# Performance work log

Measured on AMD Instinct MI355X. Metric: run time of the kernel, lower is better.

Reference implementation:

```python
import math
import jax, jax.numpy as jnp
from jax import lax
import numpy as np

D_MODEL = 2048
BATCH = 1
SEQ = 16384
DEPTH = 2

EPS = 1e-6
D_MIX = D_MODEL
GDN_HEADS = 8
GDN_DK = 128
GDN_DV = 128
GDN_CONV = 4
GDN_CHUNK = 64
MLA_HEADS = 4
MLA_Q_RANK = 448
MLA_KV_RANK = 128
MLA_NOPE = 128
MLA_ROPE = 64
MLA_DV = 128
MLA_BLOCK = 128
ROPE_THETA = 10000.0
SWA_HEADS = 8
SWA_KV_HEADS = 2
SWA_DH = 64
SWA_WINDOW = 128
D_FF = 5632
FFN_CONV = 3

GDN_QK = GDN_HEADS * GDN_DK
GDN_V = GDN_HEADS * GDN_DV
MLA_OUT = MLA_HEADS * MLA_DV
SWA_OUT = SWA_HEADS * SWA_DH
SWA_KV = SWA_KV_HEADS * SWA_DH
IN_SIZES = (GDN_QK, GDN_QK, GDN_V, GDN_V, GDN_HEADS, GDN_HEADS,
            MLA_Q_RANK, MLA_KV_RANK, MLA_ROPE,
            SWA_OUT, SWA_KV, SWA_KV)
D_IN = int(sum(IN_SIZES))
IN_SPLITS = tuple(int(s) for s in np.cumsum(IN_SIZES)[:-1])
N_MOD = 6


def rmsnorm(x, w):
    xf = x.astype(jnp.float32)
    y = xf * lax.rsqrt(jnp.mean(xf * xf, axis=-1, keepdims=True) + EPS)
    return (y * w.astype(jnp.float32)).astype(x.dtype)


def l2norm(x):
    xf = x.astype(jnp.float32)
    return xf * lax.rsqrt(jnp.sum(xf * xf, axis=-1, keepdims=True) + EPS)


def causal_dwconv(x, w):
    K = w.shape[0]
    S = x.shape[1]
    xp = jnp.pad(x, ((0, 0), (K - 1, 0), (0, 0)))
    return sum(xp[:, j:j + S] * w[j] for j in range(K))


def rope(x, positions):
    half = x.shape[-1] // 2
    inv = ROPE_THETA ** (-jnp.arange(half, dtype=jnp.float32) / half)
    ang = positions.astype(jnp.float32)[..., None, None] * inv
    cos, sin = jnp.cos(ang), jnp.sin(ang)
    xf = x.astype(jnp.float32)
    x1, x2 = xf[..., :half], xf[..., half:]
    return jnp.concatenate([x1 * cos - x2 * sin, x2 * cos + x1 * sin], axis=-1).astype(x.dtype)


def alibi_slopes(n):
    return 2.0 ** (-8.0 * (jnp.arange(n, dtype=jnp.float32) + 1.0) / n)


def gated_delta_rule_chunked(q, k, v, g, beta):
    B, S, H, DK = q.shape
    DV = v.shape[-1]
    C = GDN_CHUNK
    N = S // C

    def chunks(t):
        t = t.astype(jnp.float32).reshape((B, N, C, H) + t.shape[3:])
        return jnp.moveaxis(t, 3, 1)

    q = chunks(q) * (DK ** -0.5)
    k = chunks(k)
    v = chunks(v)
    beta = chunks(beta)
    gc = jnp.cumsum(chunks(g), axis=-1)
    incl = jnp.tril(jnp.ones((C, C), bool))
    strict = jnp.tril(jnp.ones((C, C), bool), -1)
    diff = gc[..., :, None] - gc[..., None, :]
    decay = jnp.where(incl, jnp.exp(jnp.where(incl, diff, 0.0)), 0.0)
    k_beta = k * beta[..., None]
    kk = jnp.einsum('bhnid,bhnjd->bhnij', k_beta, k)
    a_mat = jnp.eye(C, dtype=jnp.float32) + jnp.where(strict, kk * decay, 0.0)
    u = lax.linalg.triangular_solve(a_mat, v * beta[..., None], left_side=True, lower=True,
                                    unit_diagonal=True)
    w = lax.linalg.triangular_solve(a_mat, k_beta * jnp.exp(gc)[..., None], left_side=True,
                                    lower=True, unit_diagonal=True)
    qk = jnp.einsum('bhnid,bhnjd->bhnij', q, k) * decay
    q_dec = q * jnp.exp(gc)[..., None]
    k_tail = k * jnp.exp(gc[..., -1:] - gc)[..., None]
    g_tot = jnp.exp(gc[..., -1])
    xs = tuple(jnp.moveaxis(t, 2, 0) for t in (u, w, qk, q_dec, k_tail, g_tot))

    def step(state, inp):
        u_n, w_n, qk_n, qd_n, kt_n, gt_n = inp
        v_new = u_n - jnp.einsum('bhck,bhkv->bhcv', w_n, state)
        o_n = (jnp.einsum('bhck,bhkv->bhcv', qd_n, state)
               + jnp.einsum('bhij,bhjv->bhiv', qk_n, v_new))
        state = state * gt_n[..., None, None] + jnp.einsum('bhck,bhcv->bhkv', kt_n, v_new)
        return state, o_n

    s0 = jnp.zeros((B, H, DK, DV), jnp.float32)
    _, o = lax.scan(step, s0, xs)
    return o.transpose(1, 0, 3, 2, 4).reshape(B, S, H, DV)


def gdn_mixer(q, k, v, z, a, b, conv_w, a_log, dt_bias, norm_w):
    B, S, _ = q.shape
    qkv = jax.nn.silu(causal_dwconv(jnp.concatenate([q, k, v], axis=-1), conv_w))
    q, k, v = jnp.split(qkv, (GDN_QK, 2 * GDN_QK), axis=-1)
    q = l2norm(q.reshape(B, S, GDN_HEADS, GDN_DK))
    k = l2norm(k.reshape(B, S, GDN_HEADS, GDN_DK))
    v = v.reshape(B, S, GDN_HEADS, GDN_DV)
    g = -jnp.exp(a_log.astype(jnp.float32)) * jax.nn.softplus(
        a.astype(jnp.float32) + dt_bias.astype(jnp.float32))
    beta = jax.nn.sigmoid(b.astype(jnp.float32))
    o = gated_delta_rule_chunked(q, k, v, g, beta)
    o = rmsnorm(o, norm_w) * jax.nn.silu(z.astype(jnp.float32).reshape(B, S, GDN_HEADS, GDN_DV))
    return o.reshape(B, S, GDN_V).astype(z.dtype)


def mla_mixer(c_q, c_kv, k_rope_raw, positions, q_norm_w, w_uq, kv_norm_w, w_ukv):
    B, S, _ = c_q.shape
    H = MLA_HEADS
    dqk = MLA_NOPE + MLA_ROPE
    q = (rmsnorm(c_q, q_norm_w) @ w_uq).reshape(B, S, H, dqk)
    q = jnp.concatenate([q[..., :MLA_NOPE], rope(q[..., MLA_NOPE:], positions)], axis=-1)
    q = q * (dqk ** -0.5)
    kv = (rmsnorm(c_kv, kv_norm_w) @ w_ukv).reshape(B, S, H, MLA_NOPE + MLA_DV)
    k_nope, v = kv[..., :MLA_NOPE], kv[..., MLA_NOPE:]
    k_pe = rope(k_rope_raw[:, :, None, :], positions)
    k = jnp.concatenate([k_nope, jnp.broadcast_to(k_pe, (B, S, H, MLA_ROPE))], axis=-1)
    nb = S // MLA_BLOCK
    q_blocks = q.reshape(B, nb, MLA_BLOCK, H, dqk).transpose(1, 0, 2, 3, 4)
    key_idx = jnp.arange(S)

    def block(args):
        qb, n = args
        s = jnp.einsum('bqhd,bkhd->bhqk', qb, k).astype(jnp.float32)
        q_idx = n * MLA_BLOCK + jnp.arange(MLA_BLOCK)
        s = jnp.where(key_idx[None, :] <= q_idx[:, None], s, -jnp.inf)
        p = jax.nn.softmax(s, axis=-1).astype(v.dtype)
        return jnp.einsum('bhqk,bkhd->bqhd', p, v)

    out = lax.map(block, (q_blocks, jnp.arange(nb)))
    return out.transpose(1, 0, 2, 3, 4).reshape(B, S, MLA_OUT)


def swa_mixer(q, k, v, sinks):
    B, S, _ = q.shape
    W = SWA_WINDOW
    nb = S // W
    G = SWA_HEADS // SWA_KV_HEADS
    qb = q.reshape(B, nb, W, SWA_KV_HEADS, G, SWA_DH)
    kb = k.reshape(B, nb, W, SWA_KV_HEADS, SWA_DH)
    vb = v.reshape(B, nb, W, SWA_KV_HEADS, SWA_DH)

    def with_prev(t):
        prev = jnp.concatenate([jnp.zeros_like(t[:, :1]), t[:, :-1]], axis=1)
        return jnp.concatenate([prev, t], axis=2)

    kk, vv = with_prev(kb), with_prev(vb)
    s = jnp.einsum('bnqhgd,bnkhd->bnhgqk', qb, kk).astype(jnp.float32) * (SWA_DH ** -0.5)
    qi = jnp.arange(W)[:, None]
    kj = jnp.arange(2 * W)[None, :]
    dist = (qi + W - kj).astype(jnp.float32)
    key_pos = jnp.arange(nb)[:, None] * W - W + kj
    valid = ((dist >= 0) & (dist < W))[None] & (key_pos >= 0)[:, None, :]
    slopes = alibi_slopes(SWA_HEADS).reshape(SWA_KV_HEADS, G)
    s = s - slopes[:, :, None, None] * dist
    s = jnp.where(valid[None, :, None, None], s, -jnp.inf)
    sink = jnp.broadcast_to(sinks.astype(jnp.float32).reshape(SWA_KV_HEADS, G)[:, :, None, None],
                            s.shape[:-1] + (1,))
    p = jax.nn.softmax(jnp.concatenate([s, sink], axis=-1), axis=-1)[..., :-1]
    o = jnp.einsum('bnhgqk,bnkhd->bnqhgd', p.astype(v.dtype), vv)
    return o.reshape(B, S, SWA_OUT)


def setup_inputs(seed: int = 0) -> dict:
    key = jax.random.key(seed)
    ks = jax.random.split(key, 24)
    f32 = jnp.float32
    L = DEPTH

    def nrm(k, shape, scale):
        return jax.random.normal(k, shape, f32) * scale

    def gain(k, shape):
        return 1.0 + 0.05 * jax.random.normal(k, shape, f32)

    x = nrm(ks[0], (BATCH, SEQ, D_MODEL), 1.0)
    c = nrm(ks[1], (BATCH, D_MODEL), 1.0)
    start = jax.random.randint(ks[2], (BATCH, 1), 0, 1024, jnp.int32)
    positions = start + jnp.arange(SEQ, dtype=jnp.int32)[None, :]
    dt = jnp.exp(jax.random.uniform(ks[11], (L, GDN_HEADS), f32, math.log(1e-3), math.log(1e-1)))
    return {
        'x': x,
        'c': c,
        'positions': positions,
        'ada_w': nrm(ks[3], (L, D_MODEL, N_MOD * D_MODEL), 0.5 * D_MODEL ** -0.5),
        'ada_b': nrm(ks[4], (L, N_MOD * D_MODEL), 0.02),
        'mix_pre_norm': gain(ks[5], (L, D_MODEL)),
        'mix_post_norm': gain(ks[6], (L, D_MODEL)),
        'w_in': nrm(ks[7], (L, D_MODEL, D_IN), D_MODEL ** -0.5),
        'w_out': nrm(ks[8], (L, D_MIX, D_MODEL), D_MIX ** -0.5),
        'gdn_conv': nrm(ks[9], (L, GDN_CONV, 2 * GDN_QK + GDN_V), GDN_CONV ** -0.5),
        'gdn_a_log': jnp.log(jax.random.uniform(ks[10], (L, GDN_HEADS), f32, 1.0, 16.0)),
        'gdn_dt_bias': dt + jnp.log(-jnp.expm1(-dt)),
        'gdn_norm': gain(ks[12], (L, GDN_DV)),
        'mla_q_norm': gain(ks[13], (L, MLA_Q_RANK)),
        'mla_w_uq': nrm(ks[14], (L, MLA_Q_RANK, MLA_HEADS * (MLA_NOPE + MLA_ROPE)), MLA_Q_RANK ** -0.5),
        'mla_kv_norm': gain(ks[15], (L, MLA_KV_RANK)),
        'mla_w_ukv': nrm(ks[16], (L, MLA_KV_RANK, MLA_HEADS * (MLA_NOPE + MLA_DV)), MLA_KV_RANK ** -0.5),
        'swa_sinks': nrm(ks[17], (L, SWA_HEADS), 1.0),
        'ffn_pre_norm': gain(ks[18], (L, D_MODEL)),
        'ffn_post_norm': gain(ks[19], (L, D_MODEL)),
        'ffn_w_up': nrm(ks[20], (L, D_MODEL, 2 * D_FF), D_MODEL ** -0.5),
        'ffn_conv': nrm(ks[21], (L, FFN_CONV, 2 * D_FF), FFN_CONV ** -0.5),
        'ffn_conv_b': nrm(ks[22], (L, 2 * D_FF), 0.02),
        'ffn_w_down': nrm(ks[23], (L, D_FF, D_MODEL), D_FF ** -0.5),
    }


# ... rest of the reference not shown
```

## Files before the change

### kernel.hip

```cpp
#include <hip/hip_runtime.h>
#include <hip/hip_cooperative_groups.h>
#include <cstdio>
#include <cstdint>
namespace cg = cooperative_groups;

#define DI __device__ __forceinline__
typedef unsigned short bf16_t;
typedef short bf16x8 __attribute__((ext_vector_type(8)));
typedef float f32x2 __attribute__((ext_vector_type(2)));
typedef float f32x4 __attribute__((ext_vector_type(4)));
typedef float f32x16 __attribute__((ext_vector_type(16)));
typedef unsigned u32x2 __attribute__((ext_vector_type(2)));
typedef unsigned u32x4 __attribute__((ext_vector_type(4)));
typedef __bf16 bf2_t __attribute__((ext_vector_type(2)));

constexpr int S_ = 16384, D_ = 2048, DINP = 5632, DFF = 5632, DFF2 = 11264;
constexpr int NT = 512;
constexpr float EPS = 1e-6f;
constexpr float LOG2E = 1.4426950408889634f;

constexpr size_t OFF_CTRL = 0;
constexpr size_t OFF_MODP = 4096;
constexpr size_t OFF_XBAR = OFF_MODP + (size_t)2 * 16 * 12288 * 4;
constexpr size_t OFF_W = 2097152;
// ... 425 lines not shown
        rh[(i + 1) & 1] = sp[i + 1] * rp[(i + 1) * 128];
      }
      __builtin_amdgcn_sched_barrier(0);
      f32x2 acc = {rh[i & 1], 0.f};
#pragma unroll
      for (int p = 0; p < i / 2; ++p) { const f32x2 lp = (p & 1) ? (f32x2){CUR[p >> 1].z, CUR[p >> 1].w} : (f32x2){CUR[p >> 1].x, CUR[p >> 1].y}; acc = acc - lp * xx[p]; }
      if (i & 1) { const int j = i - 1; const float lj = ((j & 3) == 0) ? CUR[j >> 2].x : CUR[j >> 2].z; acc.x = fmaf(-lj, xx[j >> 1].x, acc.x); }
      const float xi = acc.x + acc.y;
      if (i & 1) xx[i >> 1].y = xi; else xx[i >> 1].x = xi;
      __builtin_amdgcn_sched_barrier(0);
    }
    float x[64];
#pragma unroll
    for (int p = 0; p < 32; ++p) { x[2 * p] = xx[p].x; x[2 * p + 1] = xx[p].y; }
    if (isu) {
#pragma unroll
      for (int i8 = 0; i8 < 8; ++i8) { u32x4 v = {pack2(x[8 * i8], x[8 * i8 + 1]), pack2(x[8 * i8 + 2], x[8 * i8 + 3]), pack2(x[8 * i8 + 4], x[8 * i8 + 5]), pack2(x[8 * i8 + 6], x[8 * i8 + 7])}; *(u32x4*)(Ut + cc * 64 + 8 * i8) = v; }
    } else {
      const int pp = 32 * (cc >> 5) + perm32(cc & 31);
#pragma unroll
      for (int i = 0; i < 64; ++i) Wp[i * 128 + pp] = f2bf(x[i]);
    }
  }
  __syncthreads();
}

DI bf16x8 pack_tiles(const f32x4& a, const f32x4& b) { return pack8(a.x, a.y, a.z, a.w, b.x, b.y, b.z, b.w); }
template <int CTRL> DI float dppf(float v) { return __int_as_float(__builtin_amdgcn_update_dpp(0, __float_as_int(v), CTRL, 0xf, 0xf, true)); }
DI float row16_sum(float v) { v += dppf<0xB1>(v); v += dppf<0x4E>(v); v += dppf<0x141>(v); v += dppf<0x140>(v); return v; }
constexpr size_t OFF_SSQP = OFF_GTOT + 8192;
static_assert(OFF_SSQP + (size_t)8 * S_ * 8 * 4 <= OFF_UT, "overlay3");
constexpr int SCAN_OPB = 62464;
constexpr int SCAN_SO = 2 * SCAN_OPB;
DI void gdn_scan_item(const Params& P, int l, int hh, int half, char* smem) {
  const int tid = opaque_tid(), lane = tid & 63, w = tid >> 6, l15 = lane & 15, q4 = lane >> 4;
  const size_t hb = (size_t)hh * 256;
  const bf16_t* Wp = (const bf16_t*)(P.ws + OFF_WP) + hb * 8192; const bf16_t* Qd = (const bf16_t*)(P.ws + OFF_QD) + hb * 8192;
  const bf16_t* Kt = (const bf16_t*)(P.ws + OFF_KT) + hb * 8192; const bf16_t* Zt = (const bf16_t*)(P.ws + OFF_ZT) + hb * 8192;
  const bf16_t* QK = (const bf16_t*)(P.ws + OFF_QK) + hb * 4096; const bf16_t* Ut = (const bf16_t*)(P.ws + OFF_UT) + hb * 8192;
  const float* gt = (const float*)(P.ws + OFF_GTOT) + hb;
  bf16_t* mixin = (bf16_t*)(P.ws + OFF_H);
  if (w >= 4) {
    const int lt = tid - 256, wl = w - 4;
    const int dvc = 64 * half + 16 * wl + l15; const float nw = P.gdn_norm[l * 128 + dvc];
    const int uoff = dvc * 64 + 4 * q4;
    float* ssqp = (float*)(P.ws + OFF_SSQP) + (size_t)(half * 4 + wl) * S_ * 8;
    const int g256 = (lt >> 4) * 128 + (lt & 15) * 8, l256 = (lt >> 4) * 272 + (lt & 15) * 16;
    const int g128 = (lt >> 3) * 64 + (lt & 7) * 8, l128 = (lt >> 3) * 144 + (lt & 7) * 16;
    u32x4 pw[4], pq[4], pk[4], pqk[2]; u32x2 zc[4], zn[4];
#pragma unroll
    for (int i = 0; i < 4; ++i) { pw[i] = *(const u32x4*)(Wp + g256 + i * 2048); pq[i] = *(const u32x4*)(Qd + g256 + i * 2048); pk[i] = *(const u32x4*)(Kt + g128 + i * 2048); }
#pragma unroll
    for (int i = 0; i < 2; ++i) pqk[i] = *(const u32x4*)(QK + g128 + i * 2048);
#pragma unroll
    for (int i = 0; i < 4; ++i) { *(u32x4*)(smem + l256 + i * 4352) = pw[i]; *(u32x4*)(smem + 17408 + l256 + i * 4352) = pq[i]; *(u32x4*)(smem + 34816 + l128 + i * 4608) = pk[i]; }
#pragma unroll
    for (int i = 0; i < 2; ++i) *(u32x4*)(smem + 53248 + l128 + i * 4608) = pqk[i];
#pragma unroll
    for (int i = 0; i < 4; ++i) { pw[i] = *(const u32x4*)(Wp + 8192 + g256 + i * 2048); pq[i] = *(const u32x4*)(Qd + 8192 + g256 + i * 2048); pk[i] = *(const u32x4*)(Kt + 8192 + g128 + i * 2048); }
#pragma unroll
    for (int i = 0; i < 2; ++i) pqk[i] = *(const u32x4*)(QK + 4096 + g128 + i * 2048);
#pragma unroll
    for (int it = 0; it < 4; ++it) { zc[it] = (u32x2){0u, 0u}; zn[it] = zc[it]; }
    __syncthreads();
#pragma unroll 1
    for (int n = 0; n <= 256; ++n) {
      if (n < 256) {
        char* nb = smem + ((n + 1) & 1) * SCAN_OPB;
        if (n + 1 < 256) {
#pragma unroll
          for (int i = 0; i < 4; ++i) { *(u32x4*)(nb + l256 + i * 4352) = pw[i]; *(u32x4*)(nb + 17408 + l256 + i * 4352) = pq[i]; *(u32x4*)(nb + 34816 + l128 + i * 4608) = pk[i]; }
#pragma unroll
          for (int i = 0; i < 2; ++i) *(u32x4*)(nb + 53248 + l128 + i * 4608) = pqk[i];
        }
        if (n + 2 < 256) { const size_t o8 = (size_t)(n + 2) * 8192, o4 = (size_t)(n + 2) * 4096;
#pragma unroll
          for (int i = 0; i < 4; ++i) { pw[i] = *(const u32x4*)(Wp + o8 + g256 + i * 2048); pq[i] = *(const u32x4*)(Qd + o8 + g256 + i * 2048); pk[i] = *(const u32x4*)(Kt + o8 + g128 + i * 2048); }
#pragma unroll
          for (int i = 0; i < 2; ++i) pqk[i] = *(const u32x4*)(QK + o4 + g128 + i * 2048); }
#pragma unroll
        for (int it = 0; it < 4; ++it) zn[it] = *(const u32x2*)(Zt + (size_t)n * 8192 + uoff + 16 * it);
      }
      if (n >= 1) {
        const int m = n - 1; const char* so = smem + SCAN_SO + (m & 1) * 16384 + (wl * 4) * 1024 + lane * 16;
#pragma unroll
        for (int it = 0; it < 4; ++it) {
          const f32x4 o = *(const f32x4*)(so + it * 1024);
          f32x4 ss = o * o;
          ss.x = row16_sum(ss.x); ss.y = row16_sum(ss.y); ss.z = row16_sum(ss.z); ss.w = row16_sum(ss.w);
          const int row = 64 * m + 16 * it + 4 * q4;
          if (l15 == 0) { float* sp = ssqp + (size_t)row * 8 + hh; sp[0] = ss.x; sp[8] = ss.y; sp[16] = ss.z; sp[24] = ss.w; }
          const float z0 = bflo(zc[it].x), z1 = bfhi(zc[it].x), z2 = bflo(zc[it].y), z3 = bfhi(zc[it].y);
          bf16_t* op = mixin + (size_t)row * 2048 + hh * 128 + dvc;
          op[0] = f2bf(o.x * nw * z0); op[2048] = f2bf(o.y * nw * z1); op[4096] = f2bf(o.z * nw * z2); op[6144] = f2bf(o.w * nw * z3);
        }
      }
#pragma unroll
      for (int it = 0; it < 4; ++it) zc[it] = zn[it];
      if (n < 256) __syncthreads();
    }
  } else {
    const int dvc = 64 * half + 16 * w + l15;
    const int uoff = dvc * 64 + 4 * q4;
    f32x4 St[8];
#pragma unroll
    for (int t = 0; t < 8; ++t) St[t] = (f32x4){0.f, 0.f, 0.f, 0.f};
    u32x2 uc[4], un[4]; float gcur, gn = 0.f;
#pragma unroll
    for (int it = 0; it < 4; ++it) { uc[it] = *(const u32x2*)(Ut + uoff + 16 * it); un[it] = uc[it]; }
    gcur = gt[0];
    __syncthreads();
#pragma unroll 2
    for (int n = 0; n < 256; ++n) {
      const char* cb = smem + (n & 1) * SCAN_OPB;
      const char* sWp = cb; const char* sQd = cb + 17408; const char* sKt = cb + 34816; const char* sQK = cb + 53248;
      if (n + 1 < 256) { const size_t o8 = (size_t)(n + 1) * 8192;
#pragma unroll
        for (int it = 0; it < 4; ++it) un[it] = *(const u32x2*)(Ut + o8 + uoff + 16 * it);
        gn = gt[n + 1]; }
      bf16x8 sb[4];
#pragma unroll
      for (int ks = 0; ks < 4; ++ks) sb[ks] = pack_tiles(St[2 * ks], St[2 * ks + 1]);
      f32x4 wsv[4], qs[4];
#pragma unroll
      for (int it = 0; it < 4; ++it) { wsv[it] = (f32x4){0.f, 0.f, 0.f, 0.f}; qs[it] = (f32x4){0.f, 0.f, 0.f, 0.f}; }
#pragma unroll
      for (int it = 0; it < 4; ++it)
#pragma unroll
        for (int ks = 0; ks < 4; ++ks) { const int o = (16 * it + l15) * 272 + 64 * ks + 16 * q4;
          const bf16x8 a = *(const bf16x8*)(sWp + o), a2 = *(const bf16x8*)(sQd + o);
          wsv[it] = MFMA16(a, sb[ks], wsv[it]); qs[it] = MFMA16(a2, sb[ks], qs[it]); }
      f32x4 vn[4];
#pragma unroll
      for (int it = 0; it < 4; ++it) { const f32x4 uf = {bflo(uc[it].x), bfhi(uc[it].x), bflo(uc[it].y), bfhi(uc[it].y)}; vn[it] = uf - wsv[it]; }
      bf16x8 vb[2];
#pragma unroll
      for (int ks = 0; ks < 2; ++ks) vb[ks] = pack_tiles(vn[2 * ks], vn[2 * ks + 1]);
#pragma unroll
      for (int it = 0; it < 4; ++it)
#pragma unroll
        for (int ks = 0; ks < 2; ++ks) { const bf16x8 a = *(const bf16x8*)(sQK + (16 * it + l15) * 144 + 64 * ks + 16 * q4); qs[it] = MFMA16(a, vb[ks], qs[it]); }
      { char* so = smem + SCAN_SO + (n & 1) * 16384 + (w * 4) * 1024 + lane * 16;
#pragma unroll
        for (int it = 0; it < 4; ++it) *(f32x4*)(so + it * 1024) = qs[it]; }
#pragma unroll
      for (int t = 0; t < 8; ++t) { St[t] *= gcur;
#pragma unroll
        for (int ks = 0; ks < 2; ++ks) { const bf16x8 a = *(const bf16x8*)(sKt + (16 * t + l15) * 144 + 64 * ks + 16 * q4); St[t] = MFMA16(a, vb[ks], St[t]); } }
#pragma unroll
      for (int it = 0; it < 4; ++it) uc[it] = un[it];
      gcur = gn;
      __syncthreads();
    }
  }
  __syncthreads();
}
DI void gdn_fix_phase(const Params& P) {
  const int tid = opaque_tid();
  bf16_t* mixin = (bf16_t*)(P.ws + OFF_H); const float* ssqp = (const float*)(P.ws + OFF_SSQP);
  for (int idx = blockIdx.x * NT + tid; idx < S_ * 128; idx += gridDim.x * NT) {
    const int t = idx >> 7, ck = idx & 127, h = ck >> 4;
    float sq = 0.f;
#pragma unroll
    for (int p = 0; p < 8; ++p) sq += ssqp[((size_t)p * S_ + t) * 8 + h];
    const float r = rsqrtf(sq * (1.f / 128.f) + EPS);
    u32x4* pp = (u32x4*)(mixin + (size_t)t * 2048 + ck * 8); const u32x4 v = *pp; float f[8]; unpack8(v, f);
    u32x4 o = {pack2(f[0] * r, f[1] * r), pack2(f[2] * r, f[3] * r), pack2(f[4] * r, f[5] * r), pack2(f[6] * r, f[7] * r)}; *pp = o;
  }
}

DI void mla_attn_item(const Params& P, int hd, int b, char* smem) {
  const int tid = opaque_tid(), lane = tid & 63, w = tid >> 6, wq = w & 3, hk = w >> 2, lq = lane & 31, h = lane >> 5;
  const float* qraw = (const float*)(P.ws + OFF_QRAW);
  const bf16_t* Kg = (const bf16_t*)(P.ws + OFF_KMLA) + (size_t)hd * S_ * 192;
  const bf16_t* Vg = (const bf16_t*)(P.ws + OFF_VT) + (size_t)hd * 128 * S_;
  bf16_t* mixin = (bf16_t*)(P.ws + OFF_H);
  const int q = 128 * b + 32 * wq + lq;
  bf16x8 qf[12];
  {
    const float* qp = qraw + (size_t)q * 768 + hd * 192 + 8 * h;
    const float sc = 0.07216878364870322f * LOG2E;
#pragma unroll
    for (int s = 0; s < 8; ++s) { const f32x4 a = *(const f32x4*)(qp + 16 * s), c = *(const f32x4*)(qp + 16 * s + 4);
      qf[s] = pack8(a.x * sc, a.y * sc, a.z * sc, a.w * sc, c.x * sc, c.y * sc, c.z * sc, c.w * sc); }
    const double pq = (double)P.pos[q];
#pragma unroll
    for (int s2 = 0; s2 < 2; ++s2) {
      const f32x4 a0 = *(const f32x4*)(qp + 128 + 16 * s2), a1 = *(const f32x4*)(qp + 128 + 16 * s2 + 4);
      const f32x4 b0 = *(const f32x4*)(qp + 160 + 16 * s2), b1 = *(const f32x4*)(qp + 160 + 16 * s2 + 4);
      float x1[8] = {a0.x, a0.y, a0.z, a0.w, a1.x, a1.y, a1.z, a1.w}, x2[8] = {b0.x, b0.y, b0.z, b0.w, b1.x, b1.y, b1.z, b1.w}, o1[8], o2[8];
#pragma unroll
      for (int j = 0; j < 8; ++j) { double fr = pq * kInvFreq2Pi[16 * s2 + 8 * h + j]; fr -= floor(fr); const float ff = (float)fr;
        const float sn = __builtin_amdgcn_sinf(ff), cs = __builtin_amdgcn_cosf(ff);
        o1[j] = (x1[j] * cs - x2[j] * sn) * sc; o2[j] = (x2[j] * cs + x1[j] * sn) * sc; }
      qf[8 + s2] = pack8(o1[0], o1[1], o1[2], o1[3], o1[4], o1[5], o1[6], o1[7]);
      qf[10 + s2] = pack8(o2[0], o2[1], o2[2], o2[3], o2[4], o2[5], o2[6], o2[7]);
    }
  }
  constexpr int KST = 64 * 400, VST = 128 * 144, STG = KST + VST;
  f32x16 O[4];
#pragma unroll
  for (int i = 0; i < 4; ++i)
#pragma unroll
    for (int r = 0; r < 16; ++r) O[i][r] = 0.f;
  float m_i = -1e30f, l_i = 0.f;
  const int nt = 2 * b + 2;
  u32x4 rk[3], rv[2];
  const int vrow = tid >> 3, vcc = tid & 7;
#pragma unroll
  for (int i = 0; i < 3; ++i) { const int id = tid + NT * i, row = id / 24, cc = id % 24; rk[i] = *(const u32x4*)(Kg + row * 192 + cc * 8); }
#pragma unroll
  for (int i = 0; i < 2; ++i) rv[i] = *(const u32x4*)(Vg + (size_t)(vrow + 64 * i) * S_ + vcc * 8);
#pragma unroll
  for (int i = 0; i < 3; ++i) { const int id = tid + NT * i, row = id / 24, cc = id % 24; *(u32x4*)(smem + row * 400 + cc * 16) = rk[i]; }
#pragma unroll
  for (int i = 0; i < 2; ++i) *(u32x4*)(smem + KST + (vrow + 64 * i) * 144 + vcc * 16) = rv[i];
  __syncthreads();
  for (int kt = 0; kt < nt; ++kt) {
    const char* sK = smem + (kt & 1) * STG; const char* sV = sK + KST;
    const bool more = (kt + 1 < nt);
    if (more) { const size_t ko = (size_t)(kt + 1) * 64 * 192; const int vo = (kt + 1) * 64;
#pragma unroll
      for (int i = 0; i < 3; ++i) { const int id = tid + NT * i, row = id / 24, cc = id % 24; rk[i] = *(const u32x4*)(Kg + ko + row * 192 + cc * 8); }
#pragma unroll
      for (int i = 0; i < 2; ++i) rv[i] = *(const u32x4*)(Vg + (size_t)(vrow + 64 * i) * S_ + vo + vcc * 8); }
    const int key0 = 64 * kt + 32 * hk;
    if (key0 <= 128 * b + 32 * wq) {
      f32x16 st;
#pragma unroll
      for (int r = 0; r < 16; ++r) st[r] = 0.f;
#pragma unroll
      for (int s = 0; s < 12; ++s) { const bf16x8 kf = *(const bf16x8*)(sK + (32 * hk + lq) * 400 + (2 * s + h) * 16); st = MFMA32(kf, qf[s], st); }
      if (key0 + 31 > 128 * b + 32 * wq) {
        int qrel = q - key0 - 4 * h; asm volatile("" : "+v"(qrel));
#pragma unroll
        for (int r = 0; r < 16; ++r) if ((r & 3) + 8 * (r >> 2) > qrel) st[r] = -1e30f;
      }
      float mx = st[0];
#pragma unroll
      for (int r = 1; r < 16; ++r) mx = fmaxf(mx, st[r]);
      mx = fmaxf(mx, __shfl_xor(mx, 32));
      const float m_new = fmaxf(m_i, mx), alpha = exp2f(m_i - m_new);
      float ps = 0.f;
#pragma unroll
      for (int r = 0; r < 16; ++r) { st[r] = exp2f(st[r] - m_new); ps += st[r]; }
      l_i = l_i * alpha + ps; m_i = m_new;
#pragma unroll
      for (int i = 0; i < 4; ++i)
#pragma unroll
        for (int r = 0; r < 16; ++r) O[i][r] *= alpha;
      bf16x8 pf[2];
#pragma unroll
      for (int s = 0; s < 2; ++s) pf[s] = pack8(st[8 * s], st[8 * s + 1], st[8 * s + 2], st[8 * s + 3], st[8 * s + 4], st[8 * s + 5], st[8 * s + 6], st[8 * s + 7]);
#pragma unroll
      for (int i = 0; i < 4; ++i)
#pragma unroll
        for (int s = 0; s < 2; ++s) { const char* vp = sV + (32 * i + lq) * 144 + (32 * hk + 16 * s + 4 * h) * 2;
          const u32x2 lo = *(const u32x2*)vp, hi = *(const u32x2*)(vp + 16); u32x4 vv = {lo.x, lo.y, hi.x, hi.y};
          O[i] = MFMA32(__builtin_bit_cast(bf16x8, vv), pf[s], O[i]); }
    }
    if (more) { char* dK = smem + ((kt + 1) & 1) * STG;
#pragma unroll
      for (int i = 0; i < 3; ++i) { const int id = tid + NT * i, row = id / 24, cc = id % 24; *(u32x4*)(dK + row * 400 + cc * 16) = rk[i]; }
#pragma unroll
      for (int i = 0; i < 2; ++i) *(u32x4*)(dK + KST + (vrow + 64 * i) * 144 + vcc * 16) = rv[i]; }
    __syncthreads();
  }
  float* cO = (float*)smem; float* cm = cO + 4 * 4096; float* cl = cm + 256;
  if (hk == 1) {
#pragma unroll
    for (int i = 0; i < 4; ++i)
#pragma unroll
      for (int r = 0; r < 16; ++r) cO[wq * 4096 + (i * 16 + r) * 64 + lane] = O[i][r];
    cm[wq * 64 + lane] = m_i; cl[wq * 64 + lane] = l_i;
  }
  __syncthreads();
  if (hk == 0) {
    const float m1 = cm[wq * 64 + lane], l1 = cl[wq * 64 + lane];
    const float m = fmaxf(m_i, m1), a0 = exp2f(m_i - m), a1 = exp2f(m1 - m);
    float lt = l_i * a0 + l1 * a1; lt += __shfl_xor(lt, 32);
    const float inv = 1.f / lt;
    bf16_t* op = mixin + (size_t)q * 2048 + 1024 + hd * 128;
#pragma unroll
    for (int i = 0; i < 4; ++i)
#pragma unroll
      for (int rg = 0; rg < 4; ++rg) { float v[4];
#pragma unroll
        for (int e = 0; e < 4; ++e) v[e] = (O[i][4 * rg + e] * a0 + cO[wq * 4096 + (i * 16 + 4 * rg + e) * 64 + lane] * a1) * inv;
        u32x2 pk = {pack2(v[0], v[1]), pack2(v[2], v[3])}; *(u32x2*)(op + 32 * i + 8 * rg + 4 * h) = pk; }
  }
  __syncthreads();
}

DI void swa_item(const Params& P, int l, int n, int hk2, char* smem) {
  const int tid = opaque_tid(), lane = tid & 63, w = tid >> 6, lq = lane & 31, h = lane >> 5;
  const bf16_t* proj = (const bf16_t*)(P.ws + OFF_PROJ); bf16_t* mixin = (bf16_t*)(P.ws + OFF_H);
  bf16_t* sVt = (bf16_t*)smem;
#pragma unroll
  for (int i = 0; i < 4; ++i) { const int id = tid + NT * i, key = id >> 3, dc = id & 7; const int kp = 128 * (n - 1) + key;
    u32x4 v = {0u, 0u, 0u, 0u}; if (kp >= 0) v = *(const u32x4*)(proj + (size_t)kp * DINP + C_CV + hk2 * 64 + dc * 8);
// ... 112 lines not shown
#define XB_XCNT(j)  (256  + 64 * (j))
#define XB_XSUB(j)  (1280 + 64 * (j))
#define XB_XGEN(j)  (2304 + 64 * (j))
#define XB_TOP      3328
#define XB_TOPGEN   3392
#define XCD_BAR_WORDS 3456
#define XB_SPIN_CAP (1u << 18)
#define LAS __attribute__((address_space(3)))
DI unsigned xb_ld(unsigned* p)              { return __hip_atomic_load(p, __ATOMIC_RELAXED, __HIP_MEMORY_SCOPE_AGENT); }
DI unsigned xb_add(unsigned* p, unsigned v) { return __hip_atomic_fetch_add(p, v, __ATOMIC_RELAXED, __HIP_MEMORY_SCOPE_AGENT); }
DI unsigned xb_xcc_id() { return (unsigned)__builtin_amdgcn_s_getreg((3 << 11) | 20) & 0xFu; }
#define XB_SPIN(cond, bar) do { unsigned _sp = 0; while (cond) { __builtin_amdgcn_s_sleep(1); \
    if ((++_sp & 255u) == 0u) { if (xb_ld(&(bar)[XB_TMO])) break; if (_sp > XB_SPIN_CAP) { atomicAdd(&(bar)[XB_TMO], 1u); break; } } } } while (0)
struct XcdBarrier { unsigned* bar; unsigned x; volatile LAS unsigned* st; };
DI XcdBarrier xcd_barrier_post(unsigned* bar, volatile LAS unsigned* st) {
  XcdBarrier b; b.bar = bar; b.x = xb_xcc_id(); b.st = st;
  if (threadIdx.x == 0) (void)xb_add(&bar[XB_XCNT(b.x)], 1u);
  return b;
}
DI void xcd_barrier_complete(unsigned* bar, unsigned x, unsigned& nloc, unsigned& nx) {
  const unsigned G = gridDim.x * gridDim.y * gridDim.z;
  unsigned sum, cnt, mine, sp = 0u;
  for (;;) {
    sum = 0u; cnt = 0u; mine = 0u;
#pragma unroll
    for (unsigned j = 0; j < 16; ++j) { const unsigned c = xb_ld(&bar[XB_XCNT(j)]); sum += c; cnt += (c > 0u) ? 1u : 0u; mine = (j == x) ? c : mine; }
    if (sum == G) break;
    __builtin_amdgcn_s_sleep(1);
    if ((++sp & 255u) == 0u) { if (xb_ld(&bar[XB_TMO])) break; if (sp > XB_SPIN_CAP) { atomicAdd(&bar[XB_TMO], 1u); break; } }
  }
  nloc = mine > 0u ? mine : 1u; nx = cnt > 0u ? cnt : 1u;
}
DI void xcd_barrier(char* ws_, char* smem_) {
  XcdBarrier b; b.bar = (unsigned*)(ws_ + OFF_XBAR); b.x = xb_xcc_id(); b.st = (volatile LAS unsigned*)(smem_ + 157712);
  asm volatile("s_waitcnt vmcnt(0)" ::: "memory");
  __syncthreads();
  if (threadIdx.x == 0) {
    unsigned* bar = b.bar;
    __builtin_amdgcn_s_waitcnt(0);
    unsigned nloc = b.st[0], nx = b.st[1];
    if (nloc == 0u) { xcd_barrier_complete(bar, b.x, nloc, nx); b.st[0] = nloc; b.st[1] = nx; }
    const unsigned old = xb_add(&bar[XB_XSUB(b.x)], 1u);
    const unsigned gen = old / nloc;
    if (old + 1u == (gen + 1u) * nloc) {
      __builtin_amdgcn_fence(__ATOMIC_RELEASE, "agent");
      asm volatile("s_waitcnt vmcnt(0)" ::: "memory");
      const unsigned og = xb_add(&bar[XB_TOP], 1u);
      const unsigned tg = og / nx;
      if (og + 1u == (tg + 1u) * nx) xb_add(&bar[XB_TOPGEN], 1u);
      else XB_SPIN(xb_ld(&bar[XB_TOPGEN]) == tg, bar);
      __builtin_amdgcn_fence(__ATOMIC_ACQUIRE, "agent");
      xb_add(&bar[XB_XGEN(b.x)], 1u);
      asm volatile("s_waitcnt vmcnt(0)" ::: "memory");
    } else {
      XB_SPIN(xb_ld(&bar[XB_XGEN(b.x)]) == gen, bar);
      __builtin_amdgcn_fence(__ATOMIC_ACQUIRE, "agent");
      asm volatile("s_waitcnt vmcnt(0)" ::: "memory");
    }
  }
  __syncthreads();
}

__global__ void __launch_bounds__(NT) fwd_megakernel(Params P0) {
  cg::grid_group grid = cg::this_grid();
  __shared__ __attribute__((aligned(16))) char smem[157952];
  const int tid = threadIdx.x;
  char* ws = P0.ws;
  int* ctrl = (int*)(ws + OFF_CTRL);
  if (blockIdx.x == 0 && tid < 64) ctrl[tid] = 0;
  if (blockIdx.x == 0) for (int i = tid; i < XCD_BAR_WORDS; i += NT) ((unsigned*)(ws + OFF_XBAR))[i] = 0u;
  if (tid < 4) ((unsigned*)(smem + 157712))[tid] = 0u;
  if (blockIdx.x == 0 && tid == 0) *(Params*)(ws + OFF_CTRL + 1024) = P0;
  bf16_t* Hb = (bf16_t*)(ws + OFF_H);
  for (int it = blockIdx.x; it < 192 + CV_T5; it += gridDim.x) { if (it < 192) mod_item(P0, it); else convert_item(P0, 0, it - 192, smem); }
  grid.sync();
  (void)xcd_barrier_post((unsigned*)(ws + OFF_XBAR), (volatile LAS unsigned*)(smem + 157712));
  const Params& P = *(const Params*)(ws + OFF_CTRL + 1024);
  rownorm_phase(P, P.x, nullptr, P.out, Hb, 0, 0, nullptr, 0, 1, 0, P.mix_pre, smem);
  xcd_barrier(ws, smem);
  for (int l = 0; l < 2; ++l) {
    { EpiProj epi{(bf16_t*)(ws + OFF_PROJ), (float*)(ws + OFF_AB)}; gemm_phase(Hb, 2048, (const bf16_t*)(ws + OFF_W + W_IN), 2048, 2048, 64, 22, smem, epi); }
    xcd_barrier(ws, smem);
    for (int it = blockIdx.x; it < 448; it += gridDim.x) {
      if (it < 192) mla_q_tile(P, it / 3, it % 3, smem);
      else mla_kv_tile(P, (it - 192) >> 2, (it - 192) & 3, smem);
    }
    for (int id = (blockIdx.x + 64) % gridDim.x; id < 2048; id += gridDim.x) gdn_prep_item(P, l, id >> 3, id & 7, smem);
    xcd_barrier(ws, smem);
    {
      int* sitem = (int*)(smem + 157696);
      for (;;) {
        if (tid == 0) *sitem = atomicAdd(ctrl + 16 * l, 1);
        __syncthreads(); const int item = *sitem; __syncthreads();
        if (item >= 16 + 512 + 256) break;
        if (item < 16) gdn_scan_item(P, l, item >> 1, item & 1, smem);
        else if (item < 528) { const int idx = item - 16; mla_attn_item(P, idx & 3, 127 - (idx >> 2), smem); }
        else { const int idx = item - 528; swa_item(P, l, idx >> 1, idx & 1, smem); }
      }
    }
    xcd_barrier(ws, smem);
    gdn_fix_phase(P);
    xcd_barrier(ws, smem);
    { EpiBf epi{(bf16_t*)(ws + OFF_MIXF), 2048}; gemm_phase(Hb, 2048, (const bf16_t*)(ws + OFF_W + W_OUT), 2048, 2048, 64, 8, smem, epi); }
    xcd_barrier(ws, smem);
    rownorm_phase(P, P.out, (const bf16_t*)(ws + OFF_MIXF), P.out, Hb, l, 2, P.mix_post + l * 2048, l, 4, 3, P.ffn_pre + l * 2048, smem);
    xcd_barrier(ws, smem);
    { EpiBf epi{(bf16_t*)(ws + OFF_BIG), DFF2}; gemm_phase(Hb, 2048, (const bf16_t*)(ws + OFF_W + W_UP), 2048, 2048, 64, 44, smem, epi); }
    xcd_barrier(ws, smem);
    ffn_act_phase(P, l);
    xcd_barrier(ws, smem);
    { EpiBf epi{(bf16_t*)(ws + OFF_Y), 2048}; gemm_phase((const bf16_t*)(ws + OFF_ACT), DFF, (const bf16_t*)(ws + OFF_W + W_DOWN), DFF, DFF, 64, 8, smem, epi); }
    xcd_barrier(ws, smem);
    if (l == 0) {
      for (int it = blockIdx.x; it < CV_T5; it += gridDim.x) convert_item(P, 1, it, smem);
      rownorm_phase(P, P.out, (const bf16_t*)(ws + OFF_Y), P.out, Hb, 0, 5, P.ffn_post, 1, 1, 0, P.mix_pre + 2048, smem);
      xcd_barrier(ws, smem);
    } else {
      rownorm_phase(P, P.out, (const bf16_t*)(ws + OFF_Y), P.out, nullptr, 1, 5, P.ffn_post + 2048, 1, 1, 0, nullptr, smem);
    }
  }
}

extern "C" void kernel_launch(void* const* d_in, const int* in_sizes, int n_in, void* d_out, int out_size, void* d_ws, size_t ws_size, hipStream_t stream) {
// ... 23 lines not shown
```

Baseline: 6.721 ms.

## Stage GDN scan outputs through LDS with coalesced stores and deepen prefetch pipelines

In the GDN scan, the loader warps now write the normalised, gated output tile and its row sums of squares into a shared-memory staging buffer instead of scattered global stores. The compute warps later copy that tile to global memory in coalesced 16-byte stores, lagging two chunks behind, and the scan output exchange is packed to bf16 to halve LDS traffic. The loader uses two alternating register sets for a deeper prefetch of operands. MLA attention is restructured the same way, with a two-deep register prefetch, hardware exp2, and an O rescale that is skipped when the running max is unchanged. Shared memory grows and the barrier and item-slot offsets move to match, which adds register pressure and a bf16 rounding of the intermediate scan output.

```diff
diff --git a/kernel.hip b/kernel.hip
--- a/kernel.hip
+++ b/kernel.hip
@@ -481,6 +481,7 @@
 static_assert(OFF_SSQP + (size_t)8 * S_ * 8 * 4 <= OFF_UT, "overlay3");
 constexpr int SCAN_OPB = 62464;
 constexpr int SCAN_SO = 2 * SCAN_OPB;
+constexpr int SCAN_OT = SCAN_SO + 16384;
 DI void gdn_scan_item(const Params& P, int l, int hh, int half, char* smem) {
   const int tid = opaque_tid(), lane = tid & 63, w = tid >> 6, l15 = lane & 15, q4 = lane >> 4;
   const size_t hb = (size_t)hh * 256;
@@ -489,68 +490,59 @@
   const bf16_t* QK = (const bf16_t*)(P.ws + OFF_QK) + hb * 4096; const bf16_t* Ut = (const bf16_t*)(P.ws + OFF_UT) + hb * 8192;
   const float* gt = (const float*)(P.ws + OFF_GTOT) + hb;
   bf16_t* mixin = (bf16_t*)(P.ws + OFF_H);
+  float* sSS = (float*)(smem + SCAN_OT + 16384);
   if (w >= 4) {
     const int lt = tid - 256, wl = w - 4;
     const int dvc = 64 * half + 16 * wl + l15; const float nw = P.gdn_norm[l * 128 + dvc];
     const int uoff = dvc * 64 + 4 * q4;
-    float* ssqp = (float*)(P.ws + OFF_SSQP) + (size_t)(half * 4 + wl) * S_ * 8;
     const int g256 = (lt >> 4) * 128 + (lt & 15) * 8, l256 = (lt >> 4) * 272 + (lt & 15) * 16;
     const int g128 = (lt >> 3) * 64 + (lt & 7) * 8, l128 = (lt >> 3) * 144 + (lt & 7) * 16;
-    u32x4 pw[4], pq[4], pk[4], pqk[2]; u32x2 zc[4], zn[4];
-#pragma unroll
-    for (int i = 0; i < 4; ++i) { pw[i] = *(const u32x4*)(Wp + g256 + i * 2048); pq[i] = *(const u32x4*)(Qd + g256 + i * 2048); pk[i] = *(const u32x4*)(Kt + g128 + i * 2048); }
-#pragma unroll
-    for (int i = 0; i < 2; ++i) pqk[i] = *(const u32x4*)(QK + g128 + i * 2048);
-#pragma unroll
-    for (int i = 0; i < 4; ++i) { *(u32x4*)(smem + l256 + i * 4352) = pw[i]; *(u32x4*)(smem + 17408 + l256 + i * 4352) = pq[i]; *(u32x4*)(smem + 34816 + l128 + i * 4608) = pk[i]; }
-#pragma unroll
-    for (int i = 0; i < 2; ++i) *(u32x4*)(smem + 53248 + l128 + i * 4608) = pqk[i];
-#pragma unroll
-    for (int i = 0; i < 4; ++i) { pw[i] = *(const u32x4*)(Wp + 8192 + g256 + i * 2048); pq[i] = *(const u32x4*)(Qd + 8192 + g256 + i * 2048); pk[i] = *(const u32x4*)(Kt + 8192 + g128 + i * 2048); }
-#pragma unroll
-    for (int i = 0; i < 2; ++i) pqk[i] = *(const u32x4*)(QK + 4096 + g128 + i * 2048);
-#pragma unroll
-    for (int it = 0; it < 4; ++it) { zc[it] = (u32x2){0u, 0u}; zn[it] = zc[it]; }
+    u32x4 pwA[4], pqA[4], pkA[4], pqkA[2], pwB[4], pqB[4], pkB[4], pqkB[2]; u32x2 zA[4], zB[4];
+#define LD_LOAD(PW, PQ, PK, PQK, N) { const int n__ = (N) < 255 ? (N) : 255; const size_t o8 = (size_t)n__ * 8192, o4 = (size_t)n__ * 4096; \
+    _Pragma("unroll") for (int i = 0; i < 4; ++i) { PW[i] = *(const u32x4*)(Wp + o8 + g256 + i * 2048); PQ[i] = *(const u32x4*)(Qd + o8 + g256 + i * 2048); PK[i] = *(const u32x4*)(Kt + o8 + g128 + i * 2048); } \
+    _Pragma("unroll") for (int i = 0; i < 2; ++i) PQK[i] = *(const u32x4*)(QK + o4 + g128 + i * 2048); }
+#define LZ_LOAD(Z, N) { const int n__ = (N) < 255 ? (N) : 255; _Pragma("unroll") for (int it = 0; it < 4; ++it) Z[it] = *(const u32x2*)(Zt + (size_t)n__ * 8192 + uoff + 16 * it); }
+#define LD_STAGE(PW, PQ, PK, PQK, NB) { char* nb_ = (NB); \
+    _Pragma("unroll") for (int i = 0; i < 4; ++i) { *(u32x4*)(nb_ + l256 + i * 4352) = PW[i]; *(u32x4*)(nb_ + 17408 + l256 + i * 4352) = PQ[i]; *(u32x4*)(nb_ + 34816 + l128 + i * 4608) = PK[i]; } \
+    _Pragma("unroll") for (int i = 0; i < 2; ++i) *(u32x4*)(nb_ + 53248 + l128 + i * 4608) = PQK[i]; }
+#define LD_FINISH(M, Z) { const int m = (M); const char* so = smem + SCAN_SO + (m & 1) * 8192 + (wl * 4) * 512 + lane * 8; \
+    bf16_t* ot = (bf16_t*)(smem + SCAN_OT + (m & 1) * 8192); float* sq = sSS + (m & 1) * 256 + wl * 64; \
+    _Pragma("unroll") for (int it = 0; it < 4; ++it) { \
+      const u32x2 ob = *(const u32x2*)(so + it * 512); const f32x4 o = {bflo(ob.x), bfhi(ob.x), bflo(ob.y), bfhi(ob.y)}; \
+      f32x4 ss = o * o; ss.x = row16_sum(ss.x); ss.y = row16_sum(ss.y); ss.z = row16_sum(ss.z); ss.w = row16_sum(ss.w); \
+      const int rl = 16 * it + 4 * q4; \
+      if (l15 == 0) *(f32x4*)(sq + rl) = ss; \
+      bf16_t* op = ot + rl * 64 + 16 * wl + l15; \
+      op[0] = f2bf(o.x * nw * bflo(Z[it].x)); op[64] = f2bf(o.y * nw * bfhi(Z[it].x)); op[128] = f2bf(o.z * nw * bflo(Z[it].y)); op[192] = f2bf(o.w * nw * bfhi(Z[it].y)); } }
+#define LD_STEP(PW, PQ, PK, PQK, ZU, N) { const int n_ = (N); \
+    LD_STAGE(PW, PQ, PK, PQK, smem + ((n_ + 1) & 1) * SCAN_OPB); \
+    LD_LOAD(PW, PQ, PK, PQK, n_ + 3); \
+    if (n_ >= 1) LD_FINISH(n_ - 1, ZU); \
+    LZ_LOAD(ZU, n_ + 1); \
+    __syncthreads(); }
+    LD_LOAD(pwA, pqA, pkA, pqkA, 0);
+    LD_STAGE(pwA, pqA, pkA, pqkA, smem);
+    LD_LOAD(pwA, pqA, pkA, pqkA, 1);
+    LD_LOAD(pwB, pqB, pkB, pqkB, 2);
+    LZ_LOAD(zB, 0);
+    LZ_LOAD(zA, 0);
     __syncthreads();
 #pragma unroll 1
-    for (int n = 0; n <= 256; ++n) {
-      if (n < 256) {
-        char* nb = smem + ((n + 1) & 1) * SCAN_OPB;
-        if (n + 1 < 256) {
-#pragma unroll
-          for (int i = 0; i < 4; ++i) { *(u32x4*)(nb + l256 + i * 4352) = pw[i]; *(u32x4*)(nb + 17408 + l256 + i * 4352) = pq[i]; *(u32x4*)(nb + 34816 + l128 + i * 4608) = pk[i]; }
-#pragma unroll
-          for (int i = 0; i < 2; ++i) *(u32x4*)(nb + 53248 + l128 + i * 4608) = pqk[i];
-        }
-        if (n + 2 < 256) { const size_t o8 = (size_t)(n + 2) * 8192, o4 = (size_t)(n + 2) * 4096;
-#pragma unroll
-          for (int i = 0; i < 4; ++i) { pw[i] = *(const u32x4*)(Wp + o8 + g256 + i * 2048); pq[i] = *(const u32x4*)(Qd + o8 + g256 + i * 2048); pk[i] = *(const u32x4*)(Kt + o8 + g128 + i * 2048); }
-#pragma unroll
-          for (int i = 0; i < 2; ++i) pqk[i] = *(const u32x4*)(QK + o4 + g128 + i * 2048); }
-#pragma unroll
-        for (int it = 0; it < 4; ++it) zn[it] = *(const u32x2*)(Zt + (size_t)n * 8192 + uoff + 16 * it);
-      }
-      if (n >= 1) {
-        const int m = n - 1; const char* so = smem + SCAN_SO + (m & 1) * 16384 + (wl * 4) * 1024 + lane * 16;
-#pragma unroll
-        for (int it = 0; it < 4; ++it) {
-          const f32x4 o = *(const f32x4*)(so + it * 1024);
-          f32x4 ss = o * o;
-          ss.x = row16_sum(ss.x); ss.y = row16_sum(ss.y); ss.z = row16_sum(ss.z); ss.w = row16_sum(ss.w);
-          const int row = 64 * m + 16 * it + 4 * q4;
-          if (l15 == 0) { float* sp = ssqp + (size_t)row * 8 + hh; sp[0] = ss.x; sp[8] = ss.y; sp[16] = ss.z; sp[24] = ss.w; }
-          const float z0 = bflo(zc[it].x), z1 = bfhi(zc[it].x), z2 = bflo(zc[it].y), z3 = bfhi(zc[it].y);
-          bf16_t* op = mixin + (size_t)row * 2048 + hh * 128 + dvc;
-          op[0] = f2bf(o.x * nw * z0); op[2048] = f2bf(o.y * nw * z1); op[4096] = f2bf(o.z * nw * z2); op[6144] = f2bf(o.w * nw * z3);
-        }
-      }
-#pragma unroll
-      for (int it = 0; it < 4; ++it) zc[it] = zn[it];
-      if (n < 256) __syncthreads();
-    }
+    for (int n = 0; n < 256; n += 2) {
+      LD_STEP(pwA, pqA, pkA, pqkA, zA, n);
+      LD_STEP(pwB, pqB, pkB, pqkB, zB, n + 1);
+    }
+    LD_FINISH(255, zA);
+    __syncthreads();
+#undef LD_LOAD
+#undef LZ_LOAD
+#undef LD_STAGE
+#undef LD_FINISH
+#undef LD_STEP
   } else {
     const int dvc = 64 * half + 16 * w + l15;
     const int uoff = dvc * 64 + 4 * q4;
+    float* ssqp = (float*)(P.ws + OFF_SSQP) + (size_t)(half * 4 + w) * S_ * 8;
     f32x4 St[8];
 #pragma unroll
     for (int t = 0; t < 8; ++t) St[t] = (f32x4){0.f, 0.f, 0.f, 0.f};
@@ -558,6 +550,10 @@
 #pragma unroll
     for (int it = 0; it < 4; ++it) { uc[it] = *(const u32x2*)(Ut + uoff + 16 * it); un[it] = uc[it]; }
     gcur = gt[0];
+#define CP_OUT(M) { const int m2 = (M); const char* ot = smem + SCAN_OT + (m2 & 1) * 8192; \
+      _Pragma("unroll") for (int i = 0; i < 2; ++i) { const int c = tid + 256 * i, row = c >> 3, cc = c & 7; \
+        *(u32x4*)(mixin + (size_t)(64 * m2 + row) * 2048 + hh * 128 + 64 * half + cc * 8) = *(const u32x4*)(ot + row * 128 + cc * 16); } \
+      ssqp[(size_t)(64 * m2 + lane) * 8 + hh] = sSS[(m2 & 1) * 256 + w * 64 + lane]; }
     __syncthreads();
 #pragma unroll 2
     for (int n = 0; n < 256; ++n) {
@@ -589,9 +585,9 @@
       for (int it = 0; it < 4; ++it)
 #pragma unroll
         for (int ks = 0; ks < 2; ++ks) { const bf16x8 a = *(const bf16x8*)(sQK + (16 * it + l15) * 144 + 64 * ks + 16 * q4); qs[it] = MFMA16(a, vb[ks], qs[it]); }
-      { char* so = smem + SCAN_SO + (n & 1) * 16384 + (w * 4) * 1024 + lane * 16;
-#pragma unroll
-        for (int it = 0; it < 4; ++it) *(f32x4*)(so + it * 1024) = qs[it]; }
+      { char* so = smem + SCAN_SO + (n & 1) * 8192 + (w * 4) * 512 + lane * 8;
+#pragma unroll
+        for (int it = 0; it < 4; ++it) { u32x2 ob = {pack2(qs[it].x, qs[it].y), pack2(qs[it].z, qs[it].w)}; *(u32x2*)(so + it * 512) = ob; } }
 #pragma unroll
       for (int t = 0; t < 8; ++t) { St[t] *= gcur;
 #pragma unroll
@@ -599,8 +595,13 @@
 #pragma unroll
       for (int it = 0; it < 4; ++it) uc[it] = un[it];
       gcur = gn;
+      if (n >= 2) CP_OUT(n - 2);
       __syncthreads();
     }
+    CP_OUT(254);
+    __syncthreads();
+    CP_OUT(255);
+#undef CP_OUT
   }
   __syncthreads();
 }
@@ -654,67 +655,51 @@
     for (int r = 0; r < 16; ++r) O[i][r] = 0.f;
   float m_i = -1e30f, l_i = 0.f;
   const int nt = 2 * b + 2;
-  u32x4 rk[3], rv[2];
+  u32x4 rk0[3], rv0[2], rk1[3], rv1[2];
   const int vrow = tid >> 3, vcc = tid & 7;
-#pragma unroll
-  for (int i = 0; i < 3; ++i) { const int id = tid + NT * i, row = id / 24, cc = id % 24; rk[i] = *(const u32x4*)(Kg + row * 192 + cc * 8); }
-#pragma unroll
-  for (int i = 0; i < 2; ++i) rv[i] = *(const u32x4*)(Vg + (size_t)(vrow + 64 * i) * S_ + vcc * 8);
-#pragma unroll
-  for (int i = 0; i < 3; ++i) { const int id = tid + NT * i, row = id / 24, cc = id % 24; *(u32x4*)(smem + row * 400 + cc * 16) = rk[i]; }
-#pragma unroll
-  for (int i = 0; i < 2; ++i) *(u32x4*)(smem + KST + (vrow + 64 * i) * 144 + vcc * 16) = rv[i];
-  __syncthreads();
-  for (int kt = 0; kt < nt; ++kt) {
-    const char* sK = smem + (kt & 1) * STG; const char* sV = sK + KST;
-    const bool more = (kt + 1 < nt);
-    if (more) { const size_t ko = (size_t)(kt + 1) * 64 * 192; const int vo = (kt + 1) * 64;
-#pragma unroll
-      for (int i = 0; i < 3; ++i) { const int id = tid + NT * i, row = id / 24, cc = id % 24; rk[i] = *(const u32x4*)(Kg + ko + row * 192 + cc * 8); }
-#pragma unroll
-      for (int i = 0; i < 2; ++i) rv[i] = *(const u32x4*)(Vg + (size_t)(vrow + 64 * i) * S_ + vo + vcc * 8); }
-    const int key0 = 64 * kt + 32 * hk;
-    if (key0 <= 128 * b + 32 * wq) {
-      f32x16 st;
-#pragma unroll
-      for (int r = 0; r < 16; ++r) st[r] = 0.f;
-#pragma unroll
-      for (int s = 0; s < 12; ++s) { const bf16x8 kf = *(const bf16x8*)(sK + (32 * hk + lq) * 400 + (2 * s + h) * 16); st = MFMA32(kf, qf[s], st); }
-      if (key0 + 31 > 128 * b + 32 * wq) {
-        int qrel = q - key0 - 4 * h; asm volatile("" : "+v"(qrel));
-#pragma unroll
-        for (int r = 0; r < 16; ++r) if ((r & 3) + 8 * (r >> 2) > qrel) st[r] = -1e30f;
-      }
-      float mx = st[0];
-#pragma unroll
-      for (int r = 1; r < 16; ++r) mx = fmaxf(mx, st[r]);
-      mx = fmaxf(mx, __shfl_xor(mx, 32));
-      const float m_new = fmaxf(m_i, mx), alpha = exp2f(m_i - m_new);
-      float ps = 0.f;
-#pragma unroll
-      for (int r = 0; r < 16; ++r) { st[r] = exp2f(st[r] - m_new); ps += st[r]; }
-      l_i = l_i * alpha + ps; m_i = m_new;
-#pragma unroll
-      for (int i = 0; i < 4; ++i)
-#pragma unroll
-        for (int r = 0; r < 16; ++r) O[i][r] *= alpha;
-      bf16x8 pf[2];
-#pragma unroll
-      for (int s = 0; s < 2; ++s) pf[s] = pack8(st[8 * s], st[8 * s + 1], st[8 * s + 2], st[8 * s + 3], st[8 * s + 4], st[8 * s + 5], st[8 * s + 6], st[8 * s + 7]);
-#pragma unroll
-      for (int i = 0; i < 4; ++i)
-#pragma unroll
-        for (int s = 0; s < 2; ++s) { const char* vp = sV + (32 * i + lq) * 144 + (32 * hk + 16 * s + 4 * h) * 2;
-          const u32x2 lo = *(const u32x2*)vp, hi = *(const u32x2*)(vp + 16); u32x4 vv = {lo.x, lo.y, hi.x, hi.y};
-          O[i] = MFMA32(__builtin_bit_cast(bf16x8, vv), pf[s], O[i]); }
-    }
-    if (more) { char* dK = smem + ((kt + 1) & 1) * STG;
-#pragma unroll
-      for (int i = 0; i < 3; ++i) { const int id = tid + NT * i, row = id / 24, cc = id % 24; *(u32x4*)(dK + row * 400 + cc * 16) = rk[i]; }
-#pragma unroll
-      for (int i = 0; i < 2; ++i) *(u32x4*)(dK + KST + (vrow + 64 * i) * 144 + vcc * 16) = rv[i]; }
+  const int ntl = nt - 1;
+#define AT_LOAD(RK, RV, T) { const size_t ko_ = (size_t)(T) * 64 * 192; const int vo_ = (T) * 64; \
+    _Pragma("unroll") for (int i = 0; i < 3; ++i) { const int id = tid + NT * i, row = id / 24, cc = id % 24; RK[i] = *(const u32x4*)(Kg + ko_ + row * 192 + cc * 8); } \
+    _Pragma("unroll") for (int i = 0; i < 2; ++i) RV[i] = *(const u32x4*)(Vg + (size_t)(vrow + 64 * i) * S_ + vo_ + vcc * 8); }
+#define AT_WRITE(RK, RV, ST) { char* dK = smem + (ST) * STG; \
+    _Pragma("unroll") for (int i = 0; i < 3; ++i) { const int id = tid + NT * i, row = id / 24, cc = id % 24; *(u32x4*)(dK + row * 400 + cc * 16) = RK[i]; } \
+    _Pragma("unroll") for (int i = 0; i < 2; ++i) *(u32x4*)(dK + KST + (vrow + 64 * i) * 144 + vcc * 16) = RV[i]; }
+#define AT_COMPUTE(ST, KT) { const char* sK = smem + (ST) * STG; const char* sV = sK + KST; const int key0 = 64 * (KT) + 32 * hk; \
+    if (key0 <= 128 * b + 32 * wq) { \
+      f32x16 st; _Pragma("unroll") for (int r = 0; r < 16; ++r) st[r] = 0.f; \
+      _Pragma("unroll") for (int s = 0; s < 12; ++s) { const bf16x8 kf = *(const bf16x8*)(sK + (32 * hk + lq) * 400 + (2 * s + h) * 16); st = MFMA32(kf, qf[s], st); } \
+      if (key0 + 31 > 128 * b + 32 * wq) { int qrel = q - key0 - 4 * h; asm volatile("" : "+v"(qrel)); \
+        _Pragma("unroll") for (int r = 0; r < 16; ++r) if ((r & 3) + 8 * (r >> 2) > qrel) st[r] = -1e30f; } \
+      float mx = st[0]; _Pragma("unroll") for (int r = 1; r < 16; ++r) mx = fmaxf(mx, st[r]); \
+      mx = fmaxf(mx, __shfl_xor(mx, 32)); \
+      const float m_new = fmaxf(m_i, mx), alpha = __builtin_amdgcn_exp2f(m_i - m_new); float ps = 0.f; \
+      _Pragma("unroll") for (int r = 0; r < 16; ++r) { st[r] = __builtin_amdgcn_exp2f(st[r] - m_new); ps += st[r]; } \
+      l_i = l_i * alpha + ps; \
+      if (__any(m_new != m_i)) { _Pragma("unroll") for (int i = 0; i < 4; ++i) _Pragma("unroll") for (int r = 0; r < 16; ++r) O[i][r] *= alpha; } \
+      m_i = m_new; \
+      bf16x8 pf[2]; \
+      _Pragma("unroll") for (int s = 0; s < 2; ++s) pf[s] = pack8(st[8 * s], st[8 * s + 1], st[8 * s + 2], st[8 * s + 3], st[8 * s + 4], st[8 * s + 5], st[8 * s + 6], st[8 * s + 7]); \
+      _Pragma("unroll") for (int i = 0; i < 4; ++i) _Pragma("unroll") for (int s = 0; s < 2; ++s) { const char* vp = sV + (32 * i + lq) * 144 + (32 * hk + 16 * s + 4 * h) * 2; \
+          const u32x2 lo = *(const u32x2*)vp, hi = *(const u32x2*)(vp + 16); u32x4 vv = {lo.x, lo.y, hi.x, hi.y}; \
+          O[i] = MFMA32(__builtin_bit_cast(bf16x8, vv), pf[s], O[i]); } } }
+  AT_LOAD(rk0, rv0, 0);
+  AT_LOAD(rk1, rv1, 1);
+  AT_WRITE(rk0, rv0, 0);
+  AT_LOAD(rk0, rv0, (2 < ntl ? 2 : ntl));
+  __syncthreads();
+  for (int kt = 0; kt < nt; kt += 2) {
+    AT_WRITE(rk1, rv1, 1);
+    AT_LOAD(rk1, rv1, (kt + 3 < ntl ? kt + 3 : ntl));
+    AT_COMPUTE(0, kt);
     __syncthreads();
-  }
+    AT_WRITE(rk0, rv0, 0);
+    AT_LOAD(rk0, rv0, (kt + 4 < ntl ? kt + 4 : ntl));
+    AT_COMPUTE(1, kt + 1);
+    __syncthreads();
+  }
+#undef AT_LOAD
+#undef AT_WRITE
+#undef AT_COMPUTE
   float* cO = (float*)smem; float* cm = cO + 4 * 4096; float* cl = cm + 256;
   if (hk == 1) {
 #pragma unroll
@@ -893,7 +878,7 @@
   nloc = mine > 0u ? mine : 1u; nx = cnt > 0u ? cnt : 1u;
 }
 DI void xcd_barrier(char* ws_, char* smem_) {
-  XcdBarrier b; b.bar = (unsigned*)(ws_ + OFF_XBAR); b.x = xb_xcc_id(); b.st = (volatile LAS unsigned*)(smem_ + 157712);
+  XcdBarrier b; b.bar = (unsigned*)(ws_ + OFF_XBAR); b.x = xb_xcc_id(); b.st = (volatile LAS unsigned*)(smem_ + 159760);
   asm volatile("s_waitcnt vmcnt(0)" ::: "memory");
   __syncthreads();
   if (threadIdx.x == 0) {
@@ -924,18 +909,18 @@
 
 __global__ void __launch_bounds__(NT) fwd_megakernel(Params P0) {
   cg::grid_group grid = cg::this_grid();
-  __shared__ __attribute__((aligned(16))) char smem[157952];
+  __shared__ __attribute__((aligned(16))) char smem[160512];
   const int tid = threadIdx.x;
   char* ws = P0.ws;
   int* ctrl = (int*)(ws + OFF_CTRL);
   if (blockIdx.x == 0 && tid < 64) ctrl[tid] = 0;
   if (blockIdx.x == 0) for (int i = tid; i < XCD_BAR_WORDS; i += NT) ((unsigned*)(ws + OFF_XBAR))[i] = 0u;
-  if (tid < 4) ((unsigned*)(smem + 157712))[tid] = 0u;
+  if (tid < 4) ((unsigned*)(smem + 159760))[tid] = 0u;
   if (blockIdx.x == 0 && tid == 0) *(Params*)(ws + OFF_CTRL + 1024) = P0;
   bf16_t* Hb = (bf16_t*)(ws + OFF_H);
   for (int it = blockIdx.x; it < 192 + CV_T5; it += gridDim.x) { if (it < 192) mod_item(P0, it); else convert_item(P0, 0, it - 192, smem); }
   grid.sync();
-  (void)xcd_barrier_post((unsigned*)(ws + OFF_XBAR), (volatile LAS unsigned*)(smem + 157712));
+  (void)xcd_barrier_post((unsigned*)(ws + OFF_XBAR), (volatile LAS unsigned*)(smem + 159760));
   const Params& P = *(const Params*)(ws + OFF_CTRL + 1024);
   rownorm_phase(P, P.x, nullptr, P.out, Hb, 0, 0, nullptr, 0, 1, 0, P.mix_pre, smem);
   xcd_barrier(ws, smem);
@@ -949,7 +934,7 @@
     for (int id = (blockIdx.x + 64) % gridDim.x; id < 2048; id += gridDim.x) gdn_prep_item(P, l, id >> 3, id & 7, smem);
     xcd_barrier(ws, smem);
     {
-      int* sitem = (int*)(smem + 157696);
+      int* sitem = (int*)(smem + 159744);
       for (;;) {
         if (tid == 0) *sitem = atomicAdd(ctrl + 16 * l, 1);
         __syncthreads(); const int item = *sitem; __syncthreads();
```

Result: no change. 6.629 ms (-1.4%).
